# Kernel optimization log

Hardware: AMD Instinct MI355X
Metric: run time of the kernel (lower is better)

Reference implementation:

```python
import math
import jax
import jax.numpy as jnp
from jax import lax

D_MODEL = 1024
BATCH = 8
SEQ = 4096
DEPTH = 4

CTX_LEN = 256
GRID_W = 64
N_MIXERS = 3
N_ATTN = (DEPTH + 2) // N_MIXERS
N_FNET = (DEPTH + 1) // N_MIXERS
N_RWKV = DEPTH // N_MIXERS
NORM_EPS = 1e-6

DA_HEADS = 8
DA_HEAD_DIM = D_MODEL // DA_HEADS // 2
Q_BLOCK = 128
ROPE_BASE = 10000.0
SUBLN_EPS = 1e-5

FN_GROUPS = 8
FN_GROUP_DIM = D_MODEL // FN_GROUPS

RW_HEAD_DIM = 64
RW_HEADS = D_MODEL // RW_HEAD_DIM
RW_DECAY_RANK = 64
RW_ICLR_RANK = 64
RW_GN_EPS = 64e-5


def rms_norm(x, gain, eps=NORM_EPS):
    xf = x.astype(jnp.float32)
    y = xf * lax.rsqrt(jnp.mean(xf * xf, axis=-1, keepdims=True) + eps)
    return (y * gain.astype(jnp.float32)).astype(x.dtype)


def ada_modulation(cond, w, b):
    m = jax.nn.silu(cond) @ w + b
    return jnp.split(m, 3, axis=-1)


def axial_rope_tables(n):
    rows = n // GRID_W
    row = jnp.repeat(jnp.arange(rows), GRID_W).astype(jnp.float32)
    col = jnp.tile(jnp.arange(GRID_W), rows).astype(jnp.float32)
    axis_dim = DA_HEAD_DIM // 2
    inv_freq = ROPE_BASE ** (-jnp.arange(0, axis_dim, 2, dtype=jnp.float32) / axis_dim)
    ang = jnp.stack([row[:, None] * inv_freq, col[:, None] * inv_freq], axis=1)
    return jnp.cos(ang), jnp.sin(ang)


def apply_axial_rope(t, cos, sin):
    quarter = DA_HEAD_DIM // 4
    tf = t.astype(jnp.float32).reshape(t.shape[:-1] + (2, 2, quarter))
    t1, t2 = tf[..., 0, :], tf[..., 1, :]
    c = cos[:, None, None]
    s = sin[:, None, None]
    out = jnp.stack([t1 * c - t2 * s, t2 * c + t1 * s], axis=-2)
    return out.reshape(t.shape).astype(t.dtype)


def diff_attend(q, k, v, lam):
    s = jnp.einsum('bqhzd,bkhzd->bhzqk', q, k).astype(jnp.float32)
    p = jax.nn.softmax(s, axis=-1)
    a = p[:, :, 0] - lam * p[:, :, 1]
    return jnp.einsum('bhqk,bkhe->bqhe', a.astype(v.dtype), v)


def diff_attention(h_lat, h_ctx, cos, sin, w_in, lam_q, lam_k, subln_gain, w_out, lambda_init, need_ctx_out):
    B, N, D = h_lat.shape
    H, d = DA_HEADS, DA_HEAD_DIM
    scale = d ** -0.5

    def project(h):
        L = h.shape[1]
        q, k, v, z = jnp.split(h @ w_in, 4, axis=-1)
        return (q.reshape(B, L, H, 2, d) * scale, k.reshape(B, L, H, 2, d),
                v.reshape(B, L, H, 2 * d), z)

    q_l, k_l, v_l, z_l = project(h_lat)
    q_c, k_c, v_c, z_c = project(h_ctx)
    q_l = apply_axial_rope(q_l, cos, sin)
    k_l = apply_axial_rope(k_l, cos, sin)
    lq = lam_q.astype(jnp.float32)
    lk = lam_k.astype(jnp.float32)
    lam = jnp.exp(jnp.sum(lq[0] * lk[0])) - jnp.exp(jnp.sum(lq[1] * lk[1])) + lambda_init

    def finish(o, z):
        L = o.shape[1]
        of = o.astype(jnp.float32)
        of = of * lax.rsqrt(jnp.mean(of * of, axis=-1, keepdims=True) + SUBLN_EPS)
        of = of * subln_gain.astype(jnp.float32) * (1.0 - lambda_init)
        return (of.reshape(B, L, D).astype(z.dtype) * jax.nn.silu(z)) @ w_out

    k_all = jnp.concatenate([k_c, k_l], axis=1)
    v_all = jnp.concatenate([v_c, v_l], axis=1)
    n_blocks = N // Q_BLOCK
    q_blocks = q_l.reshape(B, n_blocks, Q_BLOCK, H, 2, d).swapaxes(0, 1)
    o_l = lax.map(lambda qb: diff_attend(qb, k_all, v_all, lam), q_blocks)
    o_l = o_l.swapaxes(0, 1).reshape(B, N, H, 2 * d)
    y_l = finish(o_l, z_l)
    y_c = finish(diff_attend(q_c, k_c, v_c, lam), z_c) if need_ctx_out else None
    return y_l, y_c


def fourier_mix(h, w_in, w_group, w_out):
    B, L, D = h.shape
    u, z = jnp.split(h @ w_in, 2, axis=-1)
    ug = u.astype(jnp.float32).reshape(B, L, FN_GROUPS, FN_GROUP_DIM)
    f = jnp.fft.fftn(ug, axes=(1, 3), norm='ortho').real.astype(h.dtype)
    y = jnp.einsum('blgc,gce->blge', f, w_group).reshape(B, L, D)
    return (y * jax.nn.silu(z)) @ w_out


def centred_shift(s):
    sp = jnp.pad(s, ((0, 0), (1, 1), (0, 0)))
    return 0.5 * (sp[:, :-2] + sp[:, 2:])


def rwkv7_features(h, w_in, mu, w0, w_up, a0, a_up, k_k, k_a):
    B, L, D = h.shape
    p = h @ w_in
    s, z = p[..., :-D], p[..., -D:]
    s = s + mu * (centred_shift(s) - s)
    r, k, v = s[..., :D], s[..., D:2 * D], s[..., 2 * D:3 * D]
    wd = s[..., 3 * D:3 * D + 2 * RW_DECAY_RANK].reshape(B, L, 2, RW_DECAY_RANK)
    ad = s[..., 3 * D + 2 * RW_DECAY_RANK:].reshape(B, L, 2, RW_ICLR_RANK)
    w_pre = (w0 + jnp.einsum('blzr,zrd->blzd', jnp.tanh(wd), w_up)).astype(jnp.float32)
    decay = jnp.exp(-jnp.exp(-jax.nn.softplus(-w_pre) - 0.5))
    a = jax.nn.sigmoid((a0 + jnp.einsum('blzr,zrd->blzd', ad, a_up)).astype(jnp.float32))
    kk = (k * k_k).astype(jnp.float32).reshape(B, L, RW_HEADS, RW_HEAD_DIM)
    kk = (kk * lax.rsqrt(jnp.sum(kk * kk, axis=-1, keepdims=True) + 1e-12)).reshape(B, L, D)
    k_dir = k.astype(jnp.float32)[:, :, None] * (1.0 + (a - 1.0) * k_a.astype(jnp.float32))
    b = kk[:, :, None] * a
    return r.astype(jnp.float32), v.astype(jnp.float32), z, decay, kk, k_dir, b


def to_scan_layout(t):
    B, L = t.shape[:2]
    t = jnp.stack([t[:, :, 0], jnp.flip(t[:, :, 1], axis=1)], axis=0)
    return t.transpose(2, 0, 1, 3).reshape(L, 2, B, RW_HEADS, RW_HEAD_DIM)


def wkv7_step(S, inp):
    r, w, k, v, a, b = inp
    sa = jnp.einsum('zbhij,zbhj->zbhi', S, a)
    S = S * w[..., None, :] + sa[..., :, None] * b[..., None, :] + v[..., :, None] * k[..., None, :]
    return S, jnp.einsum('zbhij,zbhj->zbhi', S, r)


def wkv7_bidirectional(S0, r, decay, k_dir, v, kk, b):
    both = lambda t: jnp.stack([t, t], axis=2)
    seqs = (to_scan_layout(both(r)), to_scan_layout(decay), to_scan_layout(k_dir),
            to_scan_layout(both(v)), to_scan_layout(both(-kk)), to_scan_layout(b))
    S, y = lax.scan(wkv7_step, S0, seqs)
    y = y[:, 0] + jnp.flip(y[:, 1], axis=0)
    return S, y.transpose(1, 0, 2, 3)


def rwkv7_output(y, r, k_dir, v, z, r_k, ln_w, ln_b, w_out):
    B, L = y.shape[:2]
    yc = y - jnp.mean(y, axis=-1, keepdims=True)
    yn = yc * lax.rsqrt(jnp.mean(yc * yc, axis=-1, keepdims=True) + RW_GN_EPS)
    yn = yn.reshape(B, L, D_MODEL) * ln_w.astype(jnp.float32) + ln_b.astype(jnp.float32)
    heads = lambda t: t.reshape(B, L, RW_HEADS, RW_HEAD_DIM)
    bonus = jnp.sum(heads(r * jnp.mean(k_dir, axis=2) * r_k.astype(jnp.float32)), axis=-1, keepdims=True) * heads(v)
    o = (yn + bonus.reshape(B, L, D_MODEL)).astype(z.dtype) * jax.nn.silu(z)
    return o @ w_out


def rwkv7_mix(h_lat, h_ctx, w_in, mu, w0, w_up, a0, a_up, k_k, k_a, r_k, ln_w, ln_b, w_out, need_ctx_out):
    B = h_lat.shape[0]
    r_c, v_c, z_c, dec_c, kk_c, kd_c, b_c = rwkv7_features(h_ctx, w_in, mu, w0, w_up, a0, a_up, k_k, k_a)
    r_l, v_l, z_l, dec_l, kk_l, kd_l, b_l = rwkv7_features(h_lat, w_in, mu, w0, w_up, a0, a_up, k_k, k_a)
    S0 = jnp.zeros((2, B, RW_HEADS, RW_HEAD_DIM, RW_HEAD_DIM), jnp.float32)
    S_c, y_c = wkv7_bidirectional(S0, r_c, dec_c, kd_c, v_c, kk_c, b_c)
    _, y_l = wkv7_bidirectional(S_c, r_l, dec_l, kd_l, v_l, kk_l, b_l)
    out_l = rwkv7_output(y_l, r_l, kd_l, v_l, z_l, r_k, ln_w, ln_b, w_out)
    out_c = rwkv7_output(y_c, r_c, kd_c, v_c, z_c, r_k, ln_w, ln_b, w_out) if need_ctx_out else None
    return out_l, out_c


def setup_inputs(seed: int = 0) -> dict:
    key = jax.random.key(seed)
    ks = iter(jax.random.split(key, 32))
    D = D_MODEL
    R_ALL = 2 * RW_DECAY_RANK + 2 * RW_ICLR_RANK

    def nrm(shape, scale):
        return jax.random.normal(next(ks), shape, jnp.float32) * scale

    inputs = {}
    inputs['x'] = nrm((BATCH, SEQ, D), 1.0)
    inputs['c'] = nrm((BATCH, D), 1.0)
    inputs['ctx'] = nrm((BATCH, CTX_LEN, D), 1.0)
    inputs['c_ctx'] = nrm((D,), 1.0)
    inputs['norm_gain'] = 1.0 + nrm((DEPTH, D), 0.02)
    inputs['ada_w'] = nrm((DEPTH, D, 3 * D), 0.3 * D ** -0.5)
    inputs['ada_b'] = nrm((DEPTH, 3 * D), 0.02)
    inputs['final_gain'] = 1.0 + nrm((D,), 0.02)
    inputs['da_w_in'] = nrm((N_ATTN, D, 4 * D), D ** -0.5)
    inputs['da_lam_q'] = nrm((N_ATTN, 2, DA_HEAD_DIM), 0.1)
    inputs['da_lam_k'] = nrm((N_ATTN, 2, DA_HEAD_DIM), 0.1)
    inputs['da_subln_gain'] = 1.0 + nrm((N_ATTN, 2 * DA_HEAD_DIM), 0.02)
    inputs['da_w_out'] = nrm((N_ATTN, D, D), D ** -0.5)
    inputs['fn_w_in'] = nrm((N_FNET, D, 2 * D), D ** -0.5)
    inputs['fn_w_group'] = nrm((N_FNET, FN_GROUPS, FN_GROUP_DIM, FN_GROUP_DIM), FN_GROUP_DIM ** -0.5)
    inputs['fn_w_out'] = nrm((N_FNET, D, D), D ** -0.5)
    inputs['rw_w_in'] = nrm((N_RWKV, D, 4 * D + R_ALL), D ** -0.5)
    inputs['rw_mu'] = jax.random.uniform(next(ks), (N_RWKV, 3 * D + R_ALL), jnp.float32, 0.0, 1.0)
    inputs['rw_w0'] = jax.random.uniform(next(ks), (N_RWKV, 2, D), jnp.float32, -6.5, -1.5)
    inputs['rw_w_up'] = nrm((N_RWKV, 2, RW_DECAY_RANK, D), 0.1)
    inputs['rw_a0'] = nrm((N_RWKV, 2, D), 0.1)
    inputs['rw_a_up'] = nrm((N_RWKV, 2, RW_ICLR_RANK, D), RW_ICLR_RANK ** -0.5)
    inputs['rw_k_k'] = 0.85 + nrm((N_RWKV, D), 0.02)
    inputs['rw_k_a'] = 1.0 + nrm((N_RWKV, D), 0.02)
    inputs['rw_r_k'] = nrm((N_RWKV, D), 0.1)
    inputs['rw_ln_w'] = 1.0 + nrm((N_RWKV, D), 0.02)
    inputs['rw_ln_b'] = nrm((N_RWKV, D), 0.02)
    inputs['rw_w_out'] = nrm((N_RWKV, D, D), D ** -0.5)
    return inputs


def reference(x, c, ctx, c_ctx, norm_gain, ada_w, ada_b, final_gain,
              da_w_in, da_lam_q, da_lam_k, da_subln_gain, da_w_out,
              fn_w_in, fn_w_group, fn_w_out,
              rw_w_in, rw_mu, rw_w0, rw_w_up, rw_a0, rw_a_up, rw_k_k, rw_k_a, rw_r_k,
              rw_ln_w, rw_ln_b, rw_w_out):
    cos, sin = axial_rope_tables(x.shape[1])
    x_lat, x_ctx = x, ctx
    for i in range(DEPTH):
        last = i == DEPTH - 1
        kind = i % N_MIXERS
        j = i // N_MIXERS
        sh, sc, gt = ada_modulation(c, ada_w[i], ada_b[i])
        sh_c, sc_c, gt_c = ada_modulation(c_ctx, ada_w[i], ada_b[i])
        h_lat = rms_norm(x_lat, norm_gain[i]) * (1.0 + sc[:, None, :]) + sh[:, None, :]
        h_ctx = rms_norm(x_ctx, norm_gain[i]) * (1.0 + sc_c) + sh_c
        if kind == 0:
            lambda_init = 0.8 - 0.6 * math.exp(-0.3 * i)
            y_lat, y_ctx = diff_attention(h_lat, h_ctx, cos, sin, da_w_in[j], da_lam_q[j], da_lam_k[j],
                                          da_subln_gain[j], da_w_out[j], lambda_init, not last)
        elif kind == 1:
            y_lat = fourier_mix(h_lat, fn_w_in[j], fn_w_group[j], fn_w_out[j])
            y_ctx = None if last else fourier_mix(h_ctx, fn_w_in[j], fn_w_group[j], fn_w_out[j])
# ... rest of the reference not shown
```

## Files before the change

### kernel.hip

```cpp
#include <hip/hip_runtime.h>
#include <hip/hip_cooperative_groups.h>
#include <cstdio>
#include <cstdint>
#include <cmath>
namespace cg = cooperative_groups;

constexpr int TL = 32768, TCX = 2048, TT = TL + TCX, DM = 1024;
constexpr float QK_C2 = 0.125f * 1.4426950408889634f;
typedef float f32x2_t __attribute__((ext_vector_type(2)));
typedef __bf16 bf16x2_t __attribute__((ext_vector_type(2)));
__device__ __forceinline__ unsigned pkbf(float lo, float hi) { f32x2_t v = {lo, hi}; bf16x2_t b = __builtin_convertvector(v, bf16x2_t); return __builtin_bit_cast(unsigned, b); }
__device__ __forceinline__ float bflo(unsigned u) { return __uint_as_float(u << 16); }
__device__ __forceinline__ float bfhi(unsigned u) { return __uint_as_float(u & 0xffff0000u); }
__device__ __forceinline__ float bf1(unsigned short u) { return __uint_as_float(((unsigned)u) << 16); }
__device__ __forceinline__ float silu_f(float z) { return z * __builtin_amdgcn_rcpf(1.f + __expf(-z)); }
__device__ __forceinline__ int opaque_tid() { int t = threadIdx.x; asm volatile("" : "+v"(t)); return t; }
namespace pg8 {
#define PG8_LAS __attribute__((address_space(3)))
typedef unsigned short bf16_t;
typedef short bf16x8 __attribute__((ext_vector_type(8)));
typedef float f32x4 __attribute__((ext_vector_type(4)));
typedef unsigned u32x4 __attribute__((ext_vector_type(4)));
constexpr int BM = 256, BK = 64, HALF = 128, HTB = HALF * BK * 2  , STAGE_BYTES = 8 * HTB, NXCD = 8, WGM = 8;

// ... 259 lines not shown
#pragma unroll
            for (int b = 0; b < 2; ++b)
#pragma unroll
                for (int m = 0; m < 4; ++m)
#pragma unroll
                    for (int n = 0; n < 2; ++n) acc[a][b][m][n] = (f32x4){0.f, 0.f, 0.f, 0.f};
        cur = nxt; cA = nA; cB = nB; ++ui;
        if constexpr (ALIGN_EPI) { if (wr == 1) PG8_BAR; }
    }
    PG8_WAIT_V(0);
    if constexpr (!ALIGN_EPI) { if (wr == 0) PG8_BAR; }
    PG8_BAR;
    if constexpr (Epi::AFTER_DRAIN) { E.fused(acc, cur, wr, wc, fr, fq, lds, wid, lane); S.done(cur); }
#undef PG8_SA
#undef PG8_SB
#undef PG8_STAGE
#undef PG8_LDA
#undef PG8_LDB
#undef PG8_MMA
#undef PG8_WAIT_V
#undef PG8_WAIT_L
#undef PG8_BAR
#undef PG8_SCHED
}
}
#define LAS __attribute__((address_space(3)))
namespace att {
using bf16x8 = __attribute__((ext_vector_type(8))) short;
using s16x4 = __attribute__((ext_vector_type(4))) short;
using f32x16 = __attribute__((ext_vector_type(16))) float;
using u32x4 = __attribute__((ext_vector_type(4))) unsigned;
typedef unsigned short bf16_t;
__device__ __forceinline__ int crow(int r, int hi) { return (r & 3) + 8 * (r >> 2) + 4 * hi; }
constexpr int KSLOT = 8192, VSLOT = 16384, LDS_K = 0, LDS_V = 3 * KSLOT, LDS_WS = LDS_V + 3 * VSLOT, LDS_O1 = LDS_WS + 2048;
struct Args { const bf16_t* Q; const bf16_t* K; const bf16_t* V; const bf16_t* Z; bf16_t* O; const float* gain; float lam; float oml; int n_units; };

__device__ __forceinline__ void qkt(f32x16& p0, f32x16& p1, const LAS char* Kslot, const bf16x8* qr, const f32x16& negm, int r32, int hi) {
    const LAS char* kb = Kslot + hi * 1024 + r32 * 16;
    bf16x8 kf[8];
#pragma unroll
    for (int d0 = 0; d0 < 4; ++d0) { kf[2 * d0] = *(const LAS bf16x8*)(kb + d0 * 2048); kf[2 * d0 + 1] = *(const LAS bf16x8*)(kb + d0 * 2048 + 512); }
    asm volatile("s_waitcnt lgkmcnt(0)" ::: "memory"); __builtin_amdgcn_sched_barrier(0);
    p0 = __builtin_amdgcn_mfma_f32_32x32x16_bf16(kf[0], qr[0], negm, 0, 0, 0); p1 = __builtin_amdgcn_mfma_f32_32x32x16_bf16(kf[1], qr[0], negm, 0, 0, 0);
#pragma unroll
    for (int d0 = 1; d0 < 4; ++d0) { p0 = __builtin_amdgcn_mfma_f32_32x32x16_bf16(kf[2 * d0], qr[d0], p0, 0, 0, 0); p1 = __builtin_amdgcn_mfma_f32_32x32x16_bf16(kf[2 * d0 + 1], qr[d0], p1, 0, 0, 0); }
}
__device__ __forceinline__ void kload(bf16x8* kf, const LAS char* Kslot, int r32, int hi) {
    const LAS char* kb = Kslot + hi * 1024 + r32 * 16;
#pragma unroll
    for (int d0 = 0; d0 < 4; ++d0) { kf[2 * d0] = *(const LAS bf16x8*)(kb + d0 * 2048); kf[2 * d0 + 1] = *(const LAS bf16x8*)(kb + d0 * 2048 + 512); }
}
__device__ __forceinline__ void qk_mm(f32x16& p0, f32x16& p1, const bf16x8* kf, const bf16x8* qr) {
    const f32x16 z = f32x16{};
    p0 = __builtin_amdgcn_mfma_f32_32x32x16_bf16(kf[0], qr[0], z, 0, 0, 0); p1 = __builtin_amdgcn_mfma_f32_32x32x16_bf16(kf[1], qr[0], z, 0, 0, 0);
#pragma unroll
    for (int d0 = 1; d0 < 4; ++d0) { p0 = __builtin_amdgcn_mfma_f32_32x32x16_bf16(kf[2 * d0], qr[d0], p0, 0, 0, 0); p1 = __builtin_amdgcn_mfma_f32_32x32x16_bf16(kf[2 * d0 + 1], qr[d0], p1, 0, 0, 0); }
}
__device__ __forceinline__ float rowmax(const f32x16& p0, const f32x16& p1) {
    float a = fmaxf(p0[0], p1[0]);
#pragma unroll
    for (int r = 1; r < 16; ++r) a = fmaxf(a, fmaxf(p0[r], p1[r]));
    auto rr = __builtin_amdgcn_permlane32_swap(__float_as_uint(a), __float_as_uint(a), false, false);
    return fmaxf(__uint_as_float(rr[0]), __uint_as_float(rr[1]));
}
#define ATT_VRD(buf, d0) do { _Pragma("unroll") for (int ks = 0; ks < 4; ++ks) { \
        asm volatile("ds_read_b64_tr_b16 %0,%1 offset:%c2" : "=&v"(lo[buf][ks]) : "v"(vb), "i"((d0) * 4096 + ks * 1024) : "memory"); \
        asm volatile("ds_read_b64_tr_b16 %0,%1 offset:%c2" : "=&v"(hi[buf][ks]) : "v"(vb), "i"((d0) * 4096 + ks * 1024 + 512) : "memory"); } } while (0)
#define ATT_PK(b, k) (bf16x8){lo[b][k][0], lo[b][k][1], lo[b][k][2], lo[b][k][3], hi[b][k][0], hi[b][k][1], hi[b][k][2], hi[b][k][3]}
#define ATT_MM2(da, db) do { \
        o[da] = __builtin_amdgcn_mfma_f32_32x32x16_bf16(pa0, ATT_PK(0, 0), o[da], 0, 0, 0); o[db] = __builtin_amdgcn_mfma_f32_32x32x16_bf16(pa0, ATT_PK(1, 0), o[db], 0, 0, 0); \
        o[da] = __builtin_amdgcn_mfma_f32_32x32x16_bf16(pa1, ATT_PK(0, 1), o[da], 0, 0, 0); o[db] = __builtin_amdgcn_mfma_f32_32x32x16_bf16(pa1, ATT_PK(1, 1), o[db], 0, 0, 0); \
        o[da] = __builtin_amdgcn_mfma_f32_32x32x16_bf16(pa2, ATT_PK(0, 2), o[da], 0, 0, 0); o[db] = __builtin_amdgcn_mfma_f32_32x32x16_bf16(pa2, ATT_PK(1, 2), o[db], 0, 0, 0); \
        o[da] = __builtin_amdgcn_mfma_f32_32x32x16_bf16(pa3, ATT_PK(0, 3), o[da], 0, 0, 0); o[db] = __builtin_amdgcn_mfma_f32_32x32x16_bf16(pa3, ATT_PK(1, 3), o[db], 0, 0, 0); } while (0)
__device__ __forceinline__ void pv(f32x16* o, int vb, bf16x8 pa0, bf16x8 pa1, bf16x8 pa2, bf16x8 pa3) {
    s16x4 lo[2][4], hi[2][4];
    ATT_VRD(0, 0);
    ATT_VRD(1, 1);
    asm volatile("s_waitcnt lgkmcnt(0)" ::: "memory"); __builtin_amdgcn_sched_barrier(0);
    ATT_MM2(0, 1); __builtin_amdgcn_sched_barrier(0);
    ATT_VRD(0, 2);
    ATT_VRD(1, 3);
    asm volatile("s_waitcnt lgkmcnt(0)" ::: "memory"); __builtin_amdgcn_sched_barrier(0);
    ATT_MM2(2, 3);
}
#undef ATT_MM2
#undef ATT_VRD
#undef ATT_PK
__device__ __forceinline__ void attn_pass(const Args& A, int z, int b, int h, int qrow0, bool isctx, LAS char* shm, f32x16* o) {
    const int tid = opaque_tid(), lane = tid & 63, r32 = lane & 31, hi = lane >> 5; const int wid = __builtin_amdgcn_readfirstlane(tid >> 6);
    const int NT = isctx ? 4 : 68;
    LAS float* wsf = (LAS float*)(shm + LDS_WS) + wid * 64;
    const int vb0 = (int)(unsigned)(size_t)(shm + LDS_V) + ((lane >> 4) & 1) * 32 + (lane & 3) * 8 + (4 * hi + ((lane & 15) >> 2)) * 64;
    const bf16_t* Qw = A.Q + (size_t)(qrow0 + wid * 32 + r32) * 1024 + h * 128 + z * 64;
    bf16x8 qr[4];
#pragma unroll
    for (int d0 = 0; d0 < 4; ++d0) qr[d0] = *(const bf16x8*)(Qw + d0 * 16 + hi * 8);
    const bf16_t* Kh = A.K + (size_t)((h * 2 + z) * 8 + wid) * 512 + lane * 8;
    const int pc0 = wid, pc1 = wid + 8;
    const bf16_t* Vh0 = A.V + (size_t)h * 8192 + pc0 * 512 + lane * 8;
    const bf16_t* Vh1 = A.V + (size_t)h * 8192 + pc1 * 512 + lane * 8;
    const int ctxrow = TL + b * 256, latrow = b * 4096;
#define ATT_TROW(t) ((isctx || (t) < 4) ? (ctxrow + 64 * (t)) : (latrow + 64 * ((t) - 4)))
#define ATT_DMA(t, slot, vslot) do { const size_t ro_ = (size_t)(ATT_TROW(t) >> 6) * 65536; \
        __builtin_amdgcn_global_load_lds((const unsigned*)(Kh + ro_), (LAS unsigned*)(shm + LDS_K + (slot) * KSLOT + wid * 1024), 16, 0, 0); \
        __builtin_amdgcn_global_load_lds((const unsigned*)(Vh0 + ro_), (LAS unsigned*)(shm + LDS_V + (vslot) * VSLOT + pc0 * 1024), 16, 0, 0); \
        __builtin_amdgcn_global_load_lds((const unsigned*)(Vh1 + ro_), (LAS unsigned*)(shm + LDS_V + (vslot) * VSLOT + pc1 * 1024), 16, 0, 0); } while (0)
    float mhat = 0.f, l_reg = 0.f;
#pragma unroll
    for (int d = 0; d < 4; ++d) o[d] = f32x16{};
    ATT_DMA(0, 0, 0);
    if (NT > 1) ATT_DMA(1, 1, 1);
    asm volatile("s_waitcnt vmcnt(0) lgkmcnt(0)\n\ts_barrier" ::: "memory");
    f32x16 sc0, sc1;
    { bf16x8 kf[8]; kload(kf, shm + LDS_K, r32, hi); qk_mm(sc0, sc1, kf, qr); }
    if (NT > 2) ATT_DMA(2, 2, 2);
    int sl_cur = 0;
#pragma unroll 1
    for (int t = 0; t < NT; ++t) {
        const int sl_n1 = (sl_cur == 2) ? 0 : sl_cur + 1;
        if (t > 0) {
            asm volatile("s_waitcnt vmcnt(0) lgkmcnt(0)\n\ts_barrier" ::: "memory");
            const int sl_p2 = (sl_cur == 0) ? 2 : sl_cur - 1;
            if (t + 2 < NT) ATT_DMA(t + 2, sl_p2, sl_p2);
        }
        bf16x8 kf[8];
        kload(kf, shm + LDS_K + sl_n1 * KSLOT, r32, hi);
        const float rm = rowmax(sc0, sc1);
        if (t == 0) { mhat = rm; }
        else if (__any(rm - mhat > 8.f)) {
            const float dl = fmaxf(rm - mhat, 0.f); mhat += dl;
            const float f = __builtin_amdgcn_exp2f(-dl); l_reg *= f;
            if (hi == 0) wsf[r32] = f;
            asm volatile("s_waitcnt lgkmcnt(0)" ::: "memory");
#pragma unroll
            for (int r = 0; r < 16; ++r) { const float fr_ = wsf[crow(r, hi)];
#pragma unroll
                for (int d = 0; d < 4; ++d) o[d][r] *= fr_; }
            asm volatile("s_waitcnt lgkmcnt(0)" ::: "memory");
        }
        __builtin_amdgcn_sched_barrier(0);
        f32x16 pn0, pn1;
        qk_mm(pn0, pn1, kf, qr);
        f32x2_t sacc = {0.f, 0.f};
#pragma unroll
        for (int r = 0; r < 16; r += 2) { sc0[r] = __builtin_amdgcn_exp2f(sc0[r] - mhat); sc0[r + 1] = __builtin_amdgcn_exp2f(sc0[r + 1] - mhat); sc1[r] = __builtin_amdgcn_exp2f(sc1[r] - mhat); sc1[r + 1] = __builtin_amdgcn_exp2f(sc1[r + 1] - mhat);
            sacc += (f32x2_t){sc0[r], sc0[r + 1]}; sacc += (f32x2_t){sc1[r], sc1[r + 1]}; }
        l_reg += sacc.x + sacc.y;
        u32x4 pw0, pw1, pw2, pw3;
        pw0 = (u32x4){pkbf(sc0[0], sc0[1]), pkbf(sc0[2], sc0[3]), pkbf(sc0[4], sc0[5]), pkbf(sc0[6], sc0[7])};
        pw1 = (u32x4){pkbf(sc0[8], sc0[9]), pkbf(sc0[10], sc0[11]), pkbf(sc0[12], sc0[13]), pkbf(sc0[14], sc0[15])};
        pw2 = (u32x4){pkbf(sc1[0], sc1[1]), pkbf(sc1[2], sc1[3]), pkbf(sc1[4], sc1[5]), pkbf(sc1[6], sc1[7])};
        pw3 = (u32x4){pkbf(sc1[8], sc1[9]), pkbf(sc1[10], sc1[11]), pkbf(sc1[12], sc1[13]), pkbf(sc1[14], sc1[15])};
#pragma unroll
        for (int i = 0; i < 8; ++i) { __builtin_amdgcn_sched_group_barrier(0x008, 1, 0); __builtin_amdgcn_sched_group_barrier(0x002, 14, 0); }
        __builtin_amdgcn_sched_barrier(0);
        pv(o, vb0 + sl_cur * VSLOT, __builtin_bit_cast(bf16x8, pw0), __builtin_bit_cast(bf16x8, pw1), __builtin_bit_cast(bf16x8, pw2), __builtin_bit_cast(bf16x8, pw3));
        sc0 = pn0; sc1 = pn1;
        sl_cur = sl_n1;
    }
    asm volatile("s_waitcnt lgkmcnt(0)\n\ts_barrier" ::: "memory");
#undef ATT_DMA
#undef ATT_TROW
    { auto rr = __builtin_amdgcn_permlane32_swap(__float_as_uint(l_reg), __float_as_uint(l_reg), false, false); l_reg = __uint_as_float(rr[0]) + __uint_as_float(rr[1]); }
    asm volatile("s_waitcnt lgkmcnt(0)" ::: "memory");
    if (hi == 0) wsf[32 + r32] = l_reg;
    asm volatile("s_waitcnt lgkmcnt(0)" ::: "memory");
#pragma unroll
    for (int r = 0; r < 16; ++r) { const float rl = 1.0f / wsf[32 + crow(r, hi)];
#pragma unroll
        for (int d = 0; d < 4; ++d) o[d][r] *= rl; }
    asm volatile("s_waitcnt lgkmcnt(0)" ::: "memory");
}
__device__ __forceinline__ void attn_unit(const Args& A, int b, int h, int qb, bool isctx, LAS char* shm) {
    const int tid = opaque_tid(), lane = tid & 63, r32 = lane & 31, hi = lane >> 5; const int wid = __builtin_amdgcn_readfirstlane(tid >> 6);
    const int qrow0 = isctx ? (TL + b * 256) : (b * 4096 + qb * 256);
    f32x16 o[4];
    LAS unsigned* o1s = (LAS unsigned*)(shm + LDS_O1) + wid * 2048 + lane;
    attn_pass(A, 0, b, h, qrow0, isctx, shm, o);
#pragma unroll
    for (int d = 0; d < 4; ++d)
#pragma unroll
        for (int r = 0; r < 16; r += 2) o1s[(d * 8 + (r >> 1)) * 64] = pkbf(o[d][r], o[d][r + 1]);
    asm volatile("s_waitcnt lgkmcnt(0)" ::: "memory");
    attn_pass(A, 1, b, h, qrow0, isctx, shm, o);
    float ss[16];
#pragma unroll
    for (int r = 0; r < 16; r += 2) { float s0 = 0.f, s1 = 0.f;
#pragma unroll
        for (int d = 0; d < 4; ++d) { const unsigned pk = o1s[(d * 8 + (r >> 1)) * 64];
            const float v0 = bflo(pk) - A.lam * o[d][r], v1 = bfhi(pk) - A.lam * o[d][r + 1]; o[d][r] = v0; o[d][r + 1] = v1; s0 += v0 * v0; s1 += v1 * v1; }
        ss[r] = s0; ss[r + 1] = s1; }
#pragma unroll
    for (int msk = 1; msk < 32; msk <<= 1)
#pragma unroll
        for (int r = 0; r < 16; ++r) ss[r] += __shfl_xor(ss[r], msk);
    float gn[4];
#pragma unroll
    for (int d = 0; d < 4; ++d) gn[d] = A.gain[d * 32 + r32] * A.oml;
#pragma unroll
    for (int r = 0; r < 16; ++r) {
        const float rstd = rsqrtf(ss[r] * (1.0f / 128.0f) + 1e-5f);
        const size_t off = (size_t)(qrow0 + wid * 32 + crow(r, hi)) * 1024 + h * 128 + r32;
#pragma unroll
        for (int d = 0; d < 4; ++d) { const float zv = bf1(A.Z[off + d * 32]); const float v = o[d][r] * rstd * gn[d] * silu_f(zv);
            A.O[off + d * 32] = (bf16_t)(pkbf(v, 0.f) & 0xffffu); }
        asm volatile("" ::: "memory");
    }
}
__device__ __forceinline__ void attn_phase(const Args& A, LAS char* shm, int G, int bid) {
    const int vcu = (G % 8 == 0) ? (bid % 8) * (G / 8) + bid / 8 : bid;
#pragma unroll 1
    for (int u = vcu; u < A.n_units; u += G) {
        const bool isctx = u >= 1024; const int bh = isctx ? (u - 1024) : (u >> 4); const int qb = isctx ? 0 : (u & 15);
        attn_unit(A, bh >> 3, bh & 7, qb, isctx, shm);
        asm volatile("s_waitcnt vmcnt(0) lgkmcnt(0)\n\ts_barrier" ::: "memory");
    }
}
}
typedef unsigned short bf16_t;
typedef float f32x4 __attribute__((ext_vector_type(4)));
typedef unsigned u32x4 __attribute__((ext_vector_type(4)));
typedef unsigned u32x2 __attribute__((ext_vector_type(2)));
constexpr size_t MiB = 1u << 20;
constexpr size_t WS_CTL = 0, WS_MOD = 1 * MiB, WS_ROPE = 1 * MiB + 512 * 1024, WS_BZ = 2 * MiB;
constexpr size_t WS_WDAIN = 9 * MiB, WS_WDAOUT = 25 * MiB, WS_WFNT = 29 * MiB, WS_WFNZ = 33 * MiB, WS_WFNOUT = 35 * MiB, WS_WRWIN = 37 * MiB, WS_WRWOUT = 46 * MiB;
constexpr size_t WS_XC = 48 * MiB, WS_HB = 56 * MiB, WS_BIG = 124 * MiB;
constexpr size_t WS_Q = WS_BIG, WS_K = WS_BIG + 68 * MiB, WS_V = WS_BIG + 136 * MiB, WS_Z = WS_BIG + 204 * MiB;
constexpr size_t WS_ATL = WS_BIG, WS_ATC = WS_BIG + 128 * MiB, WS_ZB = WS_BIG + 136 * MiB, WS_DFTL = 396 * MiB, WS_DFTC = 460 * MiB, WS_FOLD = WS_BIG + 204 * MiB;
constexpr size_t WS_P = WS_BIG, WS_Y1 = 413 * MiB, WS_END = 482 * MiB;
constexpr int RWN = 4352;
constexpr int LDS_BYTES = 147456;

struct Params { const float* in[28]; float* out; unsigned char* ws; };

__device__ __forceinline__ float wave_sum(float v) {
#pragma unroll
    for (int o = 1; o < 64; o <<= 1) v += __shfl_xor(v, o);
    return v;
}
__device__ __forceinline__ void tr_item(const float* W, int ldw, int N, bf16_t* WT, int ldt, LAS float* scr, int item, int lane) {
    const int nblk = N / 32, kb = item / nblk, nb = item % nblk, k0 = 64 * kb, n0 = 32 * nb;
#pragma unroll 8
    for (int i = 0; i < 32; ++i) { const int kk = 2 * i + (lane >> 5); scr[kk * 33 + (lane & 31)] = W[(size_t)(k0 + kk) * ldw + n0 + (lane & 31)]; }
    asm volatile("s_waitcnt lgkmcnt(0)" ::: "memory");
    const int c = lane & 7;
#pragma unroll
    for (int j = 0; j < 4; ++j) { const int n = (lane >> 3) + 8 * j; const LAS float* s = scr + (8 * c) * 33 + n;
// ... 72 lines not shown
                *(u32x4*)(DC + (size_t)k * 512 + cs * 256 + l0) = o; }
        }
        __syncthreads();
    }
    {
        LAS float* sc = (LAS float*)lds; LAS float* red = (LAS float*)(lds + 40960);
        bool have = false;
        for (int it = bid; it < 192; it += G) {
            if (!have) { for (int idx = tid; idx < 9216; idx += 512) { const int r = idx >> 10, k = idx & 1023; const float cv = r < 8 ? p.in[1][r * 1024 + k] : p.in[3][k]; sc[idx] = cv / (1.f + __expf(-cv)); } have = true; __syncthreads(); }
            const int i = it / 48, n = (it % 48) * 64 + (tid & 63), kq = tid >> 6;
            const float* w = p.in[5] + (size_t)i * 1024 * 3072 + n;
            float acc[9];
#pragma unroll
            for (int r = 0; r < 9; ++r) acc[r] = 0.f;
            for (int k = kq * 128; k < kq * 128 + 128; ++k) { const float wv = w[(size_t)k * 3072];
#pragma unroll
                for (int r = 0; r < 9; ++r) acc[r] += sc[r * 1024 + k] * wv; }
#pragma unroll
            for (int r = 0; r < 9; ++r) red[(kq * 9 + r) * 64 + (tid & 63)] = acc[r];
            __syncthreads();
            for (int idx = tid; idx < 576; idx += 512) { const int r = idx >> 6, col = idx & 63; float s = 0.f;
#pragma unroll
                for (int q = 0; q < 8; ++q) s += red[(q * 9 + r) * 64 + col];
                const int nn = (it % 48) * 64 + col;
                ((float*)(ws + WS_MOD))[(size_t)(i * 9 + r) * 3072 + nn] = s + p.in[6][i * 3072 + nn]; }
            __syncthreads();
        }
    }
    if (bid == 0) { for (int t = tid; t < 1024; t += 512) { const int pos = t >> 4, qd = t & 15; const float inv = powf(10000.f, -(float)qd / 16.f); const float ang = (float)pos * inv;
            ((float*)(ws + WS_ROPE))[t] = cosf(ang); ((float*)(ws + WS_ROPE))[1024 + t] = sinf(ang); } }
}
__device__ __forceinline__ void ph_phase(const float* xlat, const float* xctx, const float* gain, const float* mod, bf16_t* Hb, int G, int bid) {
    const int tid_ = opaque_tid(); const int lane = tid_ & 63, wid = tid_ >> 6;
    for (int row = bid * 8 + wid; row < TT; row += G * 8) {
        const bool lat = row < TL; const float* src = lat ? xlat + (size_t)row * 1024 : xctx + (size_t)(row - TL) * 1024; const int r = lat ? (row >> 12) : 8;
        f32x4 v[4]; float ss = 0.f;
#pragma unroll
        for (int j = 0; j < 4; ++j) { v[j] = *(const f32x4*)(src + 4 * lane + 256 * j); ss += (v[j].x * v[j].x + v[j].y * v[j].y) + (v[j].z * v[j].z + v[j].w * v[j].w); }
        const float rstd = rsqrtf(wave_sum(ss) * (1.f / 1024.f) + 1e-6f);
        const float* mr = mod + r * 3072;
#pragma unroll
        for (int j = 0; j < 4; ++j) { const int col = 4 * lane + 256 * j; const f32x4 g4 = *(const f32x4*)(gain + col), sh = *(const f32x4*)(mr + col), sc = *(const f32x4*)(mr + 1024 + col);
            const f32x4 y = v[j] * rstd * g4 * (sc + 1.f) + sh; u32x2 o; o.x = pkbf(y.x, y.y); o.y = pkbf(y.z, y.w);
            *(u32x2*)(Hb + (size_t)row * 1024 + col) = o; }
    }
}
__device__ __forceinline__ void final_phase(float* x, const float* gain, int G, int bid) {
    const int tid_ = opaque_tid(); const int lane = tid_ & 63, wid = tid_ >> 6;
    for (int row = bid * 8 + wid; row < TL; row += G * 8) {
        float* src = x + (size_t)row * 1024; f32x4 v[4]; float ss = 0.f;
#pragma unroll
        for (int j = 0; j < 4; ++j) { v[j] = *(const f32x4*)(src + 4 * lane + 256 * j); ss += (v[j].x * v[j].x + v[j].y * v[j].y) + (v[j].z * v[j].z + v[j].w * v[j].w); }
        const float rstd = rsqrtf(wave_sum(ss) * (1.f / 1024.f) + 1e-6f);
#pragma unroll
        for (int j = 0; j < 4; ++j) { const int col = 4 * lane + 256 * j; const f32x4 g4 = *(const f32x4*)(gain + col); *(f32x4*)(src + col) = v[j] * rstd * g4; }
    }
}
__device__ __forceinline__ void fnet_fold(const bf16_t* ATL, bf16_t* E, bf16_t* O, float* TA, const bf16_t* Z, bf16_t* OG, int G, int bid) {
    const int tid_ = opaque_tid(); const int lane = tid_ & 63, wid = tid_ >> 6;
    for (int row = bid * 8 + wid; row < 8192; row += G * 8) {
        const bf16_t* a1 = ATL + (size_t)row * 8192; const bf16_t* a2 = a1 + 4096; bf16_t* e = E + (size_t)row * 2048; bf16_t* od = O + (size_t)row * 2048;
        float alt = 0.f;
#pragma unroll 2
        for (int it = 0; it < 4; ++it) {
            const int j0 = (it * 64 + lane) * 8;
            const u32x4 x = *(const u32x4*)(a1 + j0), y = *(const u32x4*)(a2 + j0);
            const int mb = 4096 - j0 - 8;
            const u32x4 xm = *(const u32x4*)(a1 + mb), ym = *(const u32x4*)(a2 + mb);
            const unsigned short xe = (j0 == 0) ? (unsigned short)0 : a1[4096 - j0], ye = (j0 == 0) ? (unsigned short)0 : a2[4096 - j0];
            float fa[8], fs[8], ma[8], ms[8];
#pragma unroll
            for (int i = 0; i < 4; ++i) { fa[2 * i] = bflo(x[i]); fa[2 * i + 1] = bfhi(x[i]); fs[2 * i] = bflo(y[i]); fs[2 * i + 1] = bfhi(y[i]);
                ma[2 * i] = bflo(xm[i]); ma[2 * i + 1] = bfhi(xm[i]); ms[2 * i] = bflo(ym[i]); ms[2 * i + 1] = bfhi(ym[i]); }
            float oc[8], os[8];
            oc[0] = fa[0] + bf1(xe); os[0] = fs[0] - bf1(ye);
#pragma unroll
            for (int i = 1; i < 8; ++i) { oc[i] = fa[i] + ma[8 - i]; os[i] = fs[i] - ms[8 - i]; }
            if (j0 == 0) { oc[0] = fa[0]; os[0] = 0.f; }
            u32x4 o; o.x = pkbf(oc[0], oc[1]); o.y = pkbf(oc[2], oc[3]); o.z = pkbf(oc[4], oc[5]); o.w = pkbf(oc[6], oc[7]);
            *(u32x4*)(e + j0) = o;
            alt += (bflo(o.x) - bfhi(o.x)) + (bflo(o.y) - bfhi(o.y)) + (bflo(o.z) - bfhi(o.z)) + (bflo(o.w) - bfhi(o.w));
            o.x = pkbf(os[0], os[1]); o.y = pkbf(os[2], os[3]); o.z = pkbf(os[4], os[5]); o.w = pkbf(os[6], os[7]);
            *(u32x4*)(od + j0) = o;
        }
        alt = wave_sum(alt);
        if (lane == 0) { const float amid = bf1(a1[2048]); TA[row] = amid * 0.015625f;
            const int b = row >> 10, n = row & 1023; const size_t off = (size_t)(b * 4096 + 2048) * 1024 + n;
            const float yv = (alt + amid) * 0.015625f * silu_f(bf1(Z[off]));
// ... 286 lines not shown
            __builtin_amdgcn_fence(__ATOMIC_ACQUIRE, "agent");
            asm volatile("s_waitcnt vmcnt(0)" ::: "memory");
        }
    }
    __syncthreads();
}

#define GRID_SYNC() xcd_barrier(xbar)
template <int layer> __device__ __forceinline__ void layer_body(const Params& p, LAS char* lds, const XcdBarrier& xbar, int G, int bid) {
    unsigned char* ws = p.ws;
    float* mod = (float*)(ws + WS_MOD);
    const float* ropeC = (const float*)(ws + WS_ROPE); const float* ropeS = ropeC + 1024;
    bf16_t* Hb = (bf16_t*)(ws + WS_HB);
    float* XC = (float*)(ws + WS_XC);
    const float* x_in = p.in[0]; const float* ctx_in = p.in[2];
        const float* xl = layer == 0 ? x_in : p.out; const float* xc = layer == 0 ? ctx_in : XC;
        const float* modl = mod + (size_t)layer * 9 * 3072;
        ph_phase(xl, xc, p.in[4] + layer * 1024, modl, Hb, G, bid);
        GRID_SYNC();
        const int Mout = (layer == 3) ? TL : TT;
        const bf16_t* Wout;
        if constexpr (layer == 0 || layer == 3) {
            const int j = layer == 0 ? 0 : 1;
            pg8::EpiAttnIn E{(bf16_t*)(ws + WS_Q), (bf16_t*)(ws + WS_K), (bf16_t*)(ws + WS_V), (bf16_t*)(ws + WS_Z), ropeC, ropeS};
            GEMM_PHASE_EpiAttnIn(pg8::EpiAttnIn, Hb, ws + WS_WDAIN + (size_t)j * 8 * MiB, TT, 4096, 1024, E);
#ifdef PROBE_GIN2
            GEMM_PHASE_EpiAttnIn(pg8::EpiAttnIn, Hb, ws + WS_WDAIN + (size_t)j * 8 * MiB, TT, 4096, 1024, E);
#endif
            GRID_SYNC();
            float lam;
            { const int lane = opaque_tid() & 63; const float* lq = p.in[9] + j * 128; const float* lk = p.in[10] + j * 128;
              const float s0 = wave_sum(lq[lane] * lk[lane]), s1 = wave_sum(lq[64 + lane] * lk[64 + lane]);
              const float li = 0.8f - 0.6f * expf(-0.3f * (float)layer); lam = expf(s0) - expf(s1) + li;
              att::Args A{(const bf16_t*)(ws + WS_Q), (const bf16_t*)(ws + WS_K), (const bf16_t*)(ws + WS_V), (const bf16_t*)(ws + WS_Z), Hb, p.in[11] + j * 128, lam, 1.f - li, layer == 3 ? 1024 : 1088};
#ifndef SKIP_ATT
              att::attn_phase(A, lds, G, bid);
#endif
#ifdef PROBE_ATT2
              att::attn_phase(A, lds, G, bid);
#endif
            }
            GRID_SYNC();
            Wout = (const bf16_t*)(ws + WS_WDAOUT + (size_t)j * 2 * MiB);
        } else if constexpr (layer == 1) {
            { pg8::EpiFnT E{(bf16_t*)(ws + WS_ATL), (bf16_t*)(ws + WS_ATC)};
              GEMM_PHASE_EpiFnT(pg8::EpiFnT, ws + WS_WFNT, Hb, 2048, TT, 1024, E); }
            { pg8::EpiPlain E{(bf16_t*)(ws + WS_ZB), 1024};
              GEMM_PHASE_EpiPlain(pg8::EpiPlain, Hb, ws + WS_WFNZ, TT, 1024, 1024, E); }
            GRID_SYNC();
            fnet_fold((const bf16_t*)(ws + WS_ATL), (bf16_t*)(ws + WS_FOLD), (bf16_t*)(ws + WS_FOLD + 32 * MiB), (float*)(ws + WS_BZ), (const bf16_t*)(ws + WS_ZB), Hb, G, bid);
            GRID_SYNC();
            { pg8::EpiPlain E{(bf16_t*)(ws + WS_ATL), 8192};
              GEMM_PHASE_EpiPlain(pg8::EpiPlain, ws + WS_DFTL, ws + WS_FOLD, 2048, 8192, 2048, E); }
            GRID_SYNC();
            { pg8::EpiDftSym E{(const bf16_t*)(ws + WS_ATL), (const float*)(ws + WS_BZ), (const bf16_t*)(ws + WS_ZB), Hb};
              GEMM_PHASE(pg8::EpiDftSym, ws + WS_DFTL + 8 * MiB, ws + WS_FOLD + 32 * MiB, 2048, 8192, 2048, E); }
            { pg8::EpiDft E{(const bf16_t*)(ws + WS_ZB), Hb, TL, 256};
              GEMM_PHASE_EpiDft(pg8::EpiDft, ws + WS_DFTC, ws + WS_ATC, 256, 8192, 512, E); }
            GRID_SYNC();
            Wout = (const bf16_t*)(ws + WS_WFNOUT);
        } else {
            { pg8::EpiPlain E{(bf16_t*)(ws + WS_P), RWN};
              GEMM_PHASE_EpiPlain(pg8::EpiPlain, Hb, ws + WS_WRWIN, TT, RWN, 1024, E); }
            GRID_SYNC();
            RwArgs A{(const bf16_t*)(ws + WS_P), Hb, (bf16_t*)(ws + WS_Y1), (float*)(ws + WS_BZ), p.in[17], p.in[18], p.in[19], p.in[20], p.in[21], p.in[22], p.in[23], p.in[24]};
#ifndef SKIP_SCAN
            rwkv_scan(A, lds, G, bid);
// ... 60 lines not shown
```

Baseline: 6.202 ms.

## Stagger PV across waves, move O1 spill to global, tweak rowmax and norm loops

```diff
diff --git a/kernel.hip b/kernel.hip
--- a/kernel.hip
+++ b/kernel.hip
@@ -315,8 +315,8 @@
 using u32x4 = __attribute__((ext_vector_type(4))) unsigned;
 typedef unsigned short bf16_t;
 __device__ __forceinline__ int crow(int r, int hi) { return (r & 3) + 8 * (r >> 2) + 4 * hi; }
-constexpr int KSLOT = 8192, VSLOT = 16384, LDS_K = 0, LDS_V = 3 * KSLOT, LDS_WS = LDS_V + 3 * VSLOT, LDS_O1 = LDS_WS + 2048;
-struct Args { const bf16_t* Q; const bf16_t* K; const bf16_t* V; const bf16_t* Z; bf16_t* O; const float* gain; float lam; float oml; int n_units; };
+constexpr int KSLOT = 8192, VSLOT = 16384, LDS_K = 0, LDS_V = 3 * KSLOT, LDS_WS = LDS_V + 4 * VSLOT, LDS_CNT = LDS_WS + 2048;
+struct Args { const bf16_t* Q; const bf16_t* K; const bf16_t* V; const bf16_t* Z; bf16_t* O; const float* gain; float lam; float oml; int n_units; unsigned* o1g; };
 
 __device__ __forceinline__ void qkt(f32x16& p0, f32x16& p1, const LAS char* Kslot, const bf16x8* qr, const f32x16& negm, int r32, int hi) {
     const LAS char* kb = Kslot + hi * 1024 + r32 * 16;
@@ -333,18 +333,22 @@
 #pragma unroll
     for (int d0 = 0; d0 < 4; ++d0) { kf[2 * d0] = *(const LAS bf16x8*)(kb + d0 * 2048); kf[2 * d0 + 1] = *(const LAS bf16x8*)(kb + d0 * 2048 + 512); }
 }
-__device__ __forceinline__ void qk_mm(f32x16& p0, f32x16& p1, const bf16x8* kf, const bf16x8* qr) {
-    const f32x16 z = f32x16{};
+__device__ __forceinline__ void qk_mm(f32x16& p0, f32x16& p1, const bf16x8* kf, const bf16x8* qr, const f32x16& z) {
     p0 = __builtin_amdgcn_mfma_f32_32x32x16_bf16(kf[0], qr[0], z, 0, 0, 0); p1 = __builtin_amdgcn_mfma_f32_32x32x16_bf16(kf[1], qr[0], z, 0, 0, 0);
 #pragma unroll
     for (int d0 = 1; d0 < 4; ++d0) { p0 = __builtin_amdgcn_mfma_f32_32x32x16_bf16(kf[2 * d0], qr[d0], p0, 0, 0, 0); p1 = __builtin_amdgcn_mfma_f32_32x32x16_bf16(kf[2 * d0 + 1], qr[d0], p1, 0, 0, 0); }
 }
+__device__ __forceinline__ float max3a(float a, float b, float c) { float r; asm("v_max3_f32 %0, %1, %2, %3" : "=v"(r) : "v"(a), "v"(b), "v"(c)); return r; }
 __device__ __forceinline__ float rowmax(const f32x16& p0, const f32x16& p1) {
-    float a = fmaxf(p0[0], p1[0]);
-#pragma unroll
-    for (int r = 1; r < 16; ++r) a = fmaxf(a, fmaxf(p0[r], p1[r]));
-    auto rr = __builtin_amdgcn_permlane32_swap(__float_as_uint(a), __float_as_uint(a), false, false);
-    return fmaxf(__uint_as_float(rr[0]), __uint_as_float(rr[1]));
+    float a = max3a(p0[0], p0[1], p0[2]), b = max3a(p1[0], p1[1], p1[2]);
+#pragma unroll
+    for (int r = 3; r < 15; r += 2) { a = max3a(a, p0[r], p0[r + 1]); b = max3a(b, p1[r], p1[r + 1]); }
+    a = max3a(a, p0[15], p1[15]);
+    float m; asm("v_max_f32 %0, %1, %2" : "=v"(m) : "v"(a), "v"(b));
+    asm volatile("s_nop 1" ::: "memory");
+    auto rr = __builtin_amdgcn_permlane32_swap(__float_as_uint(m), __float_as_uint(m), false, false);
+    float o; asm("v_max_f32 %0, %1, %2" : "=v"(o) : "v"(__uint_as_float(rr[0])), "v"(__uint_as_float(rr[1])));
+    return o;
 }
 #define ATT_VRD(buf, d0) do { _Pragma("unroll") for (int ks = 0; ks < 4; ++ks) { \
         asm volatile("ds_read_b64_tr_b16 %0,%1 offset:%c2" : "=&v"(lo[buf][ks]) : "v"(vb), "i"((d0) * 4096 + ks * 1024) : "memory"); \
@@ -369,7 +373,7 @@
 #undef ATT_MM2
 #undef ATT_VRD
 #undef ATT_PK
-__device__ __forceinline__ void attn_pass(const Args& A, int z, int b, int h, int qrow0, bool isctx, LAS char* shm, f32x16* o) {
+__device__ __forceinline__ void attn_pass(const Args& A, int z, int b, int h, int qrow0, bool isctx, bool pathB, LAS char* shm, f32x16* o) {
     const int tid = opaque_tid(), lane = tid & 63, r32 = lane & 31, hi = lane >> 5; const int wid = __builtin_amdgcn_readfirstlane(tid >> 6);
     const int NT = isctx ? 4 : 68;
     LAS float* wsf = (LAS float*)(shm + LDS_WS) + wid * 64;
@@ -389,25 +393,29 @@
         __builtin_amdgcn_global_load_lds((const unsigned*)(Vh0 + ro_), (LAS unsigned*)(shm + LDS_V + (vslot) * VSLOT + pc0 * 1024), 16, 0, 0); \
         __builtin_amdgcn_global_load_lds((const unsigned*)(Vh1 + ro_), (LAS unsigned*)(shm + LDS_V + (vslot) * VSLOT + pc1 * 1024), 16, 0, 0); } while (0)
     float mhat = 0.f, l_reg = 0.f;
+    const f32x16 negm = f32x16{};
 #pragma unroll
     for (int d = 0; d < 4; ++d) o[d] = f32x16{};
     ATT_DMA(0, 0, 0);
     if (NT > 1) ATT_DMA(1, 1, 1);
     asm volatile("s_waitcnt vmcnt(0) lgkmcnt(0)\n\ts_barrier" ::: "memory");
     f32x16 sc0, sc1;
-    { bf16x8 kf[8]; kload(kf, shm + LDS_K, r32, hi); qk_mm(sc0, sc1, kf, qr); }
+    { bf16x8 kf[8]; kload(kf, shm + LDS_K, r32, hi); qk_mm(sc0, sc1, kf, qr, negm); asm volatile("s_nop 15\n\ts_nop 15" : "+v"(sc0), "+v"(sc1)); }
     if (NT > 2) ATT_DMA(2, 2, 2);
-    int sl_cur = 0;
+    int k_cur = 0, v_cur = 0, v_prev = 3;
+    u32x4 pw0 = {0u, 0u, 0u, 0u}, pw1 = pw0, pw2 = pw0, pw3 = pw0;
 #pragma unroll 1
-    for (int t = 0; t < NT; ++t) {
-        const int sl_n1 = (sl_cur == 2) ? 0 : sl_cur + 1;
+    for (int t = 0; t <= NT; ++t) {
+        const int k_n1 = (k_cur == 2) ? 0 : k_cur + 1;
         if (t > 0) {
             asm volatile("s_waitcnt vmcnt(0) lgkmcnt(0)\n\ts_barrier" ::: "memory");
-            const int sl_p2 = (sl_cur == 0) ? 2 : sl_cur - 1;
-            if (t + 2 < NT) ATT_DMA(t + 2, sl_p2, sl_p2);
-        }
-        bf16x8 kf[8];
-        kload(kf, shm + LDS_K + sl_n1 * KSLOT, r32, hi);
+            const int k_p2 = (k_cur == 0) ? 2 : k_cur - 1;
+            const int v_p2 = (v_cur + 2) & 3;
+            if (t + 2 < NT) ATT_DMA(t + 2, k_p2, v_p2);
+        }
+        if (pathB && t > 0) {
+            pv(o, vb0 + v_prev * VSLOT, __builtin_bit_cast(bf16x8, pw0), __builtin_bit_cast(bf16x8, pw1), __builtin_bit_cast(bf16x8, pw2), __builtin_bit_cast(bf16x8, pw3)); }
+        if (t < NT) {
         const float rm = rowmax(sc0, sc1);
         if (t == 0) { mhat = rm; }
         else if (__any(rm - mhat > 8.f)) {
@@ -421,25 +429,28 @@
                 for (int d = 0; d < 4; ++d) o[d][r] *= fr_; }
             asm volatile("s_waitcnt lgkmcnt(0)" ::: "memory");
         }
+        bf16x8 kf[8];
+        kload(kf, shm + LDS_K + k_n1 * KSLOT, r32, hi);
         __builtin_amdgcn_sched_barrier(0);
         f32x16 pn0, pn1;
-        qk_mm(pn0, pn1, kf, qr);
+        qk_mm(pn0, pn1, kf, qr, negm);
         f32x2_t sacc = {0.f, 0.f};
 #pragma unroll
         for (int r = 0; r < 16; r += 2) { sc0[r] = __builtin_amdgcn_exp2f(sc0[r] - mhat); sc0[r + 1] = __builtin_amdgcn_exp2f(sc0[r + 1] - mhat); sc1[r] = __builtin_amdgcn_exp2f(sc1[r] - mhat); sc1[r + 1] = __builtin_amdgcn_exp2f(sc1[r + 1] - mhat);
             sacc += (f32x2_t){sc0[r], sc0[r + 1]}; sacc += (f32x2_t){sc1[r], sc1[r + 1]}; }
         l_reg += sacc.x + sacc.y;
-        u32x4 pw0, pw1, pw2, pw3;
         pw0 = (u32x4){pkbf(sc0[0], sc0[1]), pkbf(sc0[2], sc0[3]), pkbf(sc0[4], sc0[5]), pkbf(sc0[6], sc0[7])};
         pw1 = (u32x4){pkbf(sc0[8], sc0[9]), pkbf(sc0[10], sc0[11]), pkbf(sc0[12], sc0[13]), pkbf(sc0[14], sc0[15])};
         pw2 = (u32x4){pkbf(sc1[0], sc1[1]), pkbf(sc1[2], sc1[3]), pkbf(sc1[4], sc1[5]), pkbf(sc1[6], sc1[7])};
         pw3 = (u32x4){pkbf(sc1[8], sc1[9]), pkbf(sc1[10], sc1[11]), pkbf(sc1[12], sc1[13]), pkbf(sc1[14], sc1[15])};
 #pragma unroll
-        for (int i = 0; i < 8; ++i) { __builtin_amdgcn_sched_group_barrier(0x008, 1, 0); __builtin_amdgcn_sched_group_barrier(0x002, 14, 0); }
+        for (int i = 0; i < 8; ++i) { __builtin_amdgcn_sched_group_barrier(0x008, 1, 0); __builtin_amdgcn_sched_group_barrier(0x002, 13, 0); }
         __builtin_amdgcn_sched_barrier(0);
-        pv(o, vb0 + sl_cur * VSLOT, __builtin_bit_cast(bf16x8, pw0), __builtin_bit_cast(bf16x8, pw1), __builtin_bit_cast(bf16x8, pw2), __builtin_bit_cast(bf16x8, pw3));
+        if (!pathB) {
+            pv(o, vb0 + v_cur * VSLOT, __builtin_bit_cast(bf16x8, pw0), __builtin_bit_cast(bf16x8, pw1), __builtin_bit_cast(bf16x8, pw2), __builtin_bit_cast(bf16x8, pw3)); }
         sc0 = pn0; sc1 = pn1;
-        sl_cur = sl_n1;
+        }
+        k_cur = k_n1; v_prev = v_cur; v_cur = (v_cur + 1) & 3;
     }
     asm volatile("s_waitcnt lgkmcnt(0)\n\ts_barrier" ::: "memory");
 #undef ATT_DMA
@@ -454,18 +465,18 @@
         for (int d = 0; d < 4; ++d) o[d][r] *= rl; }
     asm volatile("s_waitcnt lgkmcnt(0)" ::: "memory");
 }
-__device__ __forceinline__ void attn_unit(const Args& A, int b, int h, int qb, bool isctx, LAS char* shm) {
+__device__ __forceinline__ void attn_unit(const Args& A, int b, int h, int qb, bool isctx, bool pathB, LAS char* shm) {
     const int tid = opaque_tid(), lane = tid & 63, r32 = lane & 31, hi = lane >> 5; const int wid = __builtin_amdgcn_readfirstlane(tid >> 6);
     const int qrow0 = isctx ? (TL + b * 256) : (b * 4096 + qb * 256);
     f32x16 o[4];
-    LAS unsigned* o1s = (LAS unsigned*)(shm + LDS_O1) + wid * 2048 + lane;
-    attn_pass(A, 0, b, h, qrow0, isctx, shm, o);
+    unsigned* o1s = A.o1g + wid * 2048 + lane;
+    attn_pass(A, 0, b, h, qrow0, isctx, pathB, shm, o);
 #pragma unroll
     for (int d = 0; d < 4; ++d)
 #pragma unroll
         for (int r = 0; r < 16; r += 2) o1s[(d * 8 + (r >> 1)) * 64] = pkbf(o[d][r], o[d][r + 1]);
     asm volatile("s_waitcnt lgkmcnt(0)" ::: "memory");
-    attn_pass(A, 1, b, h, qrow0, isctx, shm, o);
+    attn_pass(A, 1, b, h, qrow0, isctx, pathB, shm, o);
     float ss[16];
 #pragma unroll
     for (int r = 0; r < 16; r += 2) { float s0 = 0.f, s1 = 0.f;
@@ -492,10 +503,19 @@
 }
 __device__ __forceinline__ void attn_phase(const Args& A, LAS char* shm, int G, int bid) {
     const int vcu = (G % 8 == 0) ? (bid % 8) * (G / 8) + bid / 8 : bid;
+    bool pathB;
+    { const int tid = opaque_tid(); LAS unsigned* cnt = (LAS unsigned*)(shm + LDS_CNT);
+      if (tid < 4) cnt[tid] = 0u;
+      __syncthreads();
+      const unsigned simd = (unsigned)__builtin_amdgcn_s_getreg((1 << 11) | (4 << 6) | 4) & 3u;
+      unsigned slot = 0u; if ((tid & 63) == 0) slot = __hip_atomic_fetch_add(cnt + simd, 1u, __ATOMIC_RELAXED, __HIP_MEMORY_SCOPE_WORKGROUP);
+      slot = (unsigned)__builtin_amdgcn_readfirstlane((int)slot);
+      pathB = (slot & 1u) != 0u;
+      __syncthreads(); }
 #pragma unroll 1
     for (int u = vcu; u < A.n_units; u += G) {
         const bool isctx = u >= 1024; const int bh = isctx ? (u - 1024) : (u >> 4); const int qb = isctx ? 0 : (u & 15);
-        attn_unit(A, bh >> 3, bh & 7, qb, isctx, shm);
+        attn_unit(A, bh >> 3, bh & 7, qb, isctx, pathB, shm);
         asm volatile("s_waitcnt vmcnt(0) lgkmcnt(0)\n\ts_barrier" ::: "memory");
     }
 }
@@ -634,28 +654,40 @@
 }
 __device__ __forceinline__ void ph_phase(const float* xlat, const float* xctx, const float* gain, const float* mod, bf16_t* Hb, int G, int bid) {
     const int tid_ = opaque_tid(); const int lane = tid_ & 63, wid = tid_ >> 6;
-    for (int row = bid * 8 + wid; row < TT; row += G * 8) {
-        const bool lat = row < TL; const float* src = lat ? xlat + (size_t)row * 1024 : xctx + (size_t)(row - TL) * 1024; const int r = lat ? (row >> 12) : 8;
-        f32x4 v[4]; float ss = 0.f;
-#pragma unroll
-        for (int j = 0; j < 4; ++j) { v[j] = *(const f32x4*)(src + 4 * lane + 256 * j); ss += (v[j].x * v[j].x + v[j].y * v[j].y) + (v[j].z * v[j].z + v[j].w * v[j].w); }
-        const float rstd = rsqrtf(wave_sum(ss) * (1.f / 1024.f) + 1e-6f);
-        const float* mr = mod + r * 3072;
-#pragma unroll
-        for (int j = 0; j < 4; ++j) { const int col = 4 * lane + 256 * j; const f32x4 g4 = *(const f32x4*)(gain + col), sh = *(const f32x4*)(mr + col), sc = *(const f32x4*)(mr + 1024 + col);
-            const f32x4 y = v[j] * rstd * g4 * (sc + 1.f) + sh; u32x2 o; o.x = pkbf(y.x, y.y); o.y = pkbf(y.z, y.w);
-            *(u32x2*)(Hb + (size_t)row * 1024 + col) = o; }
+    const int stride = G * 8;
+    for (int row0 = bid * 8 + wid; row0 < TT; row0 += 2 * stride) {
+        const int row1 = row0 + stride; const bool has1 = row1 < TT;
+        const float* s0 = row0 < TL ? xlat + (size_t)row0 * 1024 : xctx + (size_t)(row0 - TL) * 1024;
+        const float* s1 = !has1 ? s0 : (row1 < TL ? xlat + (size_t)row1 * 1024 : xctx + (size_t)(row1 - TL) * 1024);
+        f32x4 v0[4], v1[4]; float q0 = 0.f, q1 = 0.f;
+#pragma unroll
+        for (int j = 0; j < 4; ++j) { v0[j] = *(const f32x4*)(s0 + 4 * lane + 256 * j); v1[j] = *(const f32x4*)(s1 + 4 * lane + 256 * j); }
+#pragma unroll
+        for (int j = 0; j < 4; ++j) { q0 += (v0[j].x * v0[j].x + v0[j].y * v0[j].y) + (v0[j].z * v0[j].z + v0[j].w * v0[j].w); q1 += (v1[j].x * v1[j].x + v1[j].y * v1[j].y) + (v1[j].z * v1[j].z + v1[j].w * v1[j].w); }
+        const float r0 = rsqrtf(wave_sum(q0) * (1.f / 1024.f) + 1e-6f), r1 = rsqrtf(wave_sum(q1) * (1.f / 1024.f) + 1e-6f);
+        const float* m0 = mod + (row0 < TL ? (row0 >> 12) : 8) * 3072; const float* m1 = mod + (row1 < TL ? (row1 >> 12) : 8) * 3072;
+#pragma unroll
+        for (int j = 0; j < 4; ++j) { const int col = 4 * lane + 256 * j; const f32x4 g4 = *(const f32x4*)(gain + col);
+            { const f32x4 sh = *(const f32x4*)(m0 + col), sc = *(const f32x4*)(m0 + 1024 + col); const f32x4 y = v0[j] * r0 * g4 * (sc + 1.f) + sh; u32x2 o; o.x = pkbf(y.x, y.y); o.y = pkbf(y.z, y.w); *(u32x2*)(Hb + (size_t)row0 * 1024 + col) = o; }
+            if (has1) { const f32x4 sh = *(const f32x4*)(m1 + col), sc = *(const f32x4*)(m1 + 1024 + col); const f32x4 y = v1[j] * r1 * g4 * (sc + 1.f) + sh; u32x2 o; o.x = pkbf(y.x, y.y); o.y = pkbf(y.z, y.w); *(u32x2*)(Hb + (size_t)row1 * 1024 + col) = o; } }
     }
 }
 __device__ __forceinline__ void final_phase(float* x, const float* gain, int G, int bid) {
     const int tid_ = opaque_tid(); const int lane = tid_ & 63, wid = tid_ >> 6;
-    for (int row = bid * 8 + wid; row < TL; row += G * 8) {
-        float* src = x + (size_t)row * 1024; f32x4 v[4]; float ss = 0.f;
-#pragma unroll
-        for (int j = 0; j < 4; ++j) { v[j] = *(const f32x4*)(src + 4 * lane + 256 * j); ss += (v[j].x * v[j].x + v[j].y * v[j].y) + (v[j].z * v[j].z + v[j].w * v[j].w); }
-        const float rstd = rsqrtf(wave_sum(ss) * (1.f / 1024.f) + 1e-6f);
-#pragma unroll
-        for (int j = 0; j < 4; ++j) { const int col = 4 * lane + 256 * j; const f32x4 g4 = *(const f32x4*)(gain + col); *(f32x4*)(src + col) = v[j] * rstd * g4; }
+    const int stride = G * 8;
+    for (int row0 = bid * 8 + wid; row0 < TL; row0 += 2 * stride) {
+        const int row1 = row0 + stride; const bool has1 = row1 < TL;
+        float* s0 = x + (size_t)row0 * 1024; float* s1 = has1 ? x + (size_t)row1 * 1024 : s0;
+        f32x4 v0[4], v1[4]; float q0 = 0.f, q1 = 0.f;
+#pragma unroll
+        for (int j = 0; j < 4; ++j) { v0[j] = *(const f32x4*)(s0 + 4 * lane + 256 * j); v1[j] = *(const f32x4*)(s1 + 4 * lane + 256 * j); }
+#pragma unroll
+        for (int j = 0; j < 4; ++j) { q0 += (v0[j].x * v0[j].x + v0[j].y * v0[j].y) + (v0[j].z * v0[j].z + v0[j].w * v0[j].w); q1 += (v1[j].x * v1[j].x + v1[j].y * v1[j].y) + (v1[j].z * v1[j].z + v1[j].w * v1[j].w); }
+        const float r0 = rsqrtf(wave_sum(q0) * (1.f / 1024.f) + 1e-6f), r1 = rsqrtf(wave_sum(q1) * (1.f / 1024.f) + 1e-6f);
+#pragma unroll
+        for (int j = 0; j < 4; ++j) { const int col = 4 * lane + 256 * j; const f32x4 g4 = *(const f32x4*)(gain + col);
+            *(f32x4*)(s0 + col) = v0[j] * r0 * g4;
+            if (has1) *(f32x4*)(s1 + col) = v1[j] * r1 * g4; }
     }
 }
 __device__ __forceinline__ void fnet_fold(const bf16_t* ATL, bf16_t* E, bf16_t* O, float* TA, const bf16_t* Z, bf16_t* OG, int G, int bid) {
@@ -1008,7 +1040,7 @@
             { const int lane = opaque_tid() & 63; const float* lq = p.in[9] + j * 128; const float* lk = p.in[10] + j * 128;
               const float s0 = wave_sum(lq[lane] * lk[lane]), s1 = wave_sum(lq[64 + lane] * lk[64 + lane]);
               const float li = 0.8f - 0.6f * expf(-0.3f * (float)layer); lam = expf(s0) - expf(s1) + li;
-              att::Args A{(const bf16_t*)(ws + WS_Q), (const bf16_t*)(ws + WS_K), (const bf16_t*)(ws + WS_V), (const bf16_t*)(ws + WS_Z), Hb, p.in[11] + j * 128, lam, 1.f - li, layer == 3 ? 1024 : 1088};
+              att::Args A{(const bf16_t*)(ws + WS_Q), (const bf16_t*)(ws + WS_K), (const bf16_t*)(ws + WS_V), (const bf16_t*)(ws + WS_Z), Hb, p.in[11] + j * 128, lam, 1.f - li, layer == 3 ? 1024 : 1088, (unsigned*)(ws + WS_Y1) + (size_t)bid * 8 * 2048};
 #ifndef SKIP_ATT
               att::attn_phase(A, lds, G, bid);
 #endif
```

After: 6.024 ms. 1.03x faster.
